# Kernel optimization log

Measured on AMD Instinct MI355X. Metric: run time of the kernel, lower is better.

The kernel has to match this reference:

```python
"""Two-layer bidirectional hybrid encoder trunk with parallel head groups.

Each layer is a pre-RMSNorm residual block modulated by a per-sequence conditioning
vector c (adaLN shift / scale / gate). One combined input projection feeds three
parallel token mixers that all read the same modulated input:
  A) LongNet-style dilated sliding-window attention with ALiBi; three (window, dilation)
     branches (128,1), (512,4), (2048,16) merged by their softmax denominators,
  B) PoolFormer-style multi-scale centred mean pooling (windows 2,4,8,16) minus identity,
     per-group linear map and per-channel scale,
  C) NATTEN-style 2-D neighbourhood attention over a (ROWS x 64) token grid with a learned
     2-D relative position bias.
Mixer outputs are concatenated over head groups and sent through one output projection,
then a conditioned SwiGLU FFN follows. A final RMSNorm closes the trunk.

Inputs: x (BATCH, SEQ, D_MODEL), c (BATCH, D_MODEL), per-layer stacked weights.
Output: (BATCH, SEQ, D_MODEL).
"""
import jax, jax.numpy as jnp
from jax import lax
import numpy as np

D_MODEL = 1024
BATCH = 8
SEQ = 4096
DEPTH = 2

HEAD_DIM = 64
N_HEADS_A = 6
N_HEADS_C = 6
WIDTH_A = N_HEADS_A * HEAD_DIM
WIDTH_C = N_HEADS_C * HEAD_DIM
WIDTH_B = D_MODEL - WIDTH_A - WIDTH_C
POOL_WINDOWS = (2, 4, 8, 16)
N_POOL_GROUPS = len(POOL_WINDOWS)
POOL_GROUP_DIM = WIDTH_B // N_POOL_GROUPS
DILATED_CONFIGS = ((128, 1), (512, 4), (2048, 16))
GRID_W = 64
NA_ROWS_MAX = 8
NA_COLS = 16
D_FF = -(-(8 * D_MODEL) // (3 * 256)) * 256
PROJ_WIDTH = 3 * WIDTH_A + WIDTH_B + 3 * WIDTH_C
EPS = 1e-6
NEG = -1e30


def rmsnorm(x, g):
    xf = x.astype(jnp.float32)
    y = xf * lax.rsqrt(jnp.mean(xf * xf, axis=-1, keepdims=True) + EPS)
    return (y * g.astype(jnp.float32)).astype(x.dtype)


def to_heads(a, n_heads):
    b, s, _ = a.shape
    return a.reshape(b, s, n_heads, HEAD_DIM).transpose(0, 2, 1, 3)


def from_heads(a):
    b, h, s, d = a.shape
    return a.transpose(0, 2, 1, 3).reshape(b, s, h * d)


def dilated_window_branch(q, k, v, slopes, window, dil):
    """Bidirectional dilated window: query t attends to t + j*dil, |j| <= window/(2*dil).
    Positions are regrouped by t mod dil so the pattern becomes a banded window of
    +-half positions inside each residue subsequence, evaluated on 3-block bands.
    Returns normalised output (B,H,S,hd) and log-sum-exp (B,H,S), both float32."""
    B, H, S, hd = q.shape
    half = window // (2 * dil)
    blk = half
    chunk = dil * blk
    L = -(-S // chunk) * chunk
    n = L // dil
    nb = n // blk

    def prep(a):
        a = jnp.pad(a, ((0, 0), (0, 0), (0, L - S), (0, 0)))
        a = a.reshape(B, H, n, dil, hd).transpose(0, 1, 3, 2, 4)
        return a.reshape(B, H, dil, nb, blk, hd)

    def band(a):
        z = jnp.zeros_like(a[:, :, :, :1])
        prev = jnp.concatenate([z, a[:, :, :, :-1]], axis=3)
        nxt = jnp.concatenate([a[:, :, :, 1:], z], axis=3)
        return jnp.concatenate([prev, a, nxt], axis=4)

    qb = prep(q)
    kn = band(prep(k))
    vn = band(prep(v))

    qi = jnp.arange(nb)[:, None] * blk + jnp.arange(blk)[None, :]
    ki = (jnp.arange(nb)[:, None] - 1) * blk + jnp.arange(3 * blk)[None, :]
    rel = ki[:, None, :] - qi[:, :, None]
    kpos = ki[None] * dil + jnp.arange(dil)[:, None, None]
    kvalid = (ki >= 0)[None] & (kpos < S)
    allowed = (jnp.abs(rel) <= half)[None] & kvalid[:, :, None, :]
    dist = (jnp.abs(rel) * dil).astype(jnp.float32)

    s = jnp.einsum('bhrnqd,bhrnkd->bhrnqk', qb, kn,
                   preferred_element_type=jnp.float32) * (hd ** -0.5)
    s = s - slopes[None, :, None, None, None, None] * dist[None, None, None]
    s = jnp.where(allowed[None, None], s, NEG)
    m = jnp.max(s, axis=-1, keepdims=True)
    p = jnp.exp(s - m)
    den = jnp.sum(p, axis=-1)
    o = jnp.einsum('bhrnqk,bhrnkd->bhrnqd', p.astype(v.dtype), vn,
                   preferred_element_type=jnp.float32) / den[..., None]
    lse = m[..., 0] + jnp.log(den)
    o = o.reshape(B, H, dil, n, hd).transpose(0, 1, 3, 2, 4).reshape(B, H, L, hd)[:, :, :S]
    lse = lse.reshape(B, H, dil, n).transpose(0, 1, 3, 2).reshape(B, H, L)[:, :, :S]
    return o, lse


def dilated_mixture_attention(q, k, v):
    """LongNet mixture of dilations: branch outputs weighted by their softmax denominators."""
    n_h = q.shape[1]
    slopes = 2.0 ** (-8.0 * (jnp.arange(n_h, dtype=jnp.float32) + 1.0) / n_h)
    outs, lses = [], []
    for window, dil in DILATED_CONFIGS:
        o, lse = dilated_window_branch(q, k, v, slopes, window, dil)
        outs.append(o)
        lses.append(lse)
    w = jax.nn.softmax(jnp.stack(lses, axis=0), axis=0)
    return jnp.sum(w[..., None] * jnp.stack(outs, axis=0), axis=0)


def neighbourhood_attention(q, k, v, rpb):
    """2-D neighbourhood attention on the (ROWS, GRID_W) grid; window min(8,ROWS) x 16,
    clamped inside the grid; key/value rows gathered per query row; rpb (H, 15, 31)."""
    B, H, S, hd = q.shape
    R = S // GRID_W
    wr = min(NA_ROWS_MAX, R)
    q = q.reshape(B, H, R, GRID_W, hd)
    k = k.reshape(B, H, R, GRID_W, hd)
    v = v.reshape(B, H, R, GRID_W, hd)
    rows = jnp.arange(R)
    rstart = jnp.clip(rows - wr // 2, 0, R - wr)
    krow = rstart[:, None] + jnp.arange(wr)[None, :]
    kg = k[:, :, krow]
    vg = v[:, :, krow]
    cols = jnp.arange(GRID_W)
    cstart = jnp.clip(cols - NA_COLS // 2, 0, GRID_W - NA_COLS)
    col_in = (cols[None, :] >= cstart[:, None]) & (cols[None, :] < cstart[:, None] + NA_COLS)
    s = jnp.einsum('bhrqd,bhrikd->bhrqik', q, kg,
                   preferred_element_type=jnp.float32) * (hd ** -0.5)
    dr = krow - rows[:, None] + (NA_ROWS_MAX - 1)
    dc = jnp.clip(cols[None, :] - cols[:, None] + NA_COLS - 1, 0, 2 * NA_COLS - 2)
    bias = rpb[:, dr[:, None, :, None], dc[None, :, None, :]]
    s = s + bias[None].astype(jnp.float32)
    s = jnp.where(col_in[:, None, :], s, NEG)
    p = jax.nn.softmax(s, axis=(-2, -1))
    o = jnp.einsum('bhrqik,bhrikd->bhrqd', p.astype(v.dtype), vg,
                   preferred_element_type=jnp.float32)
    return o.reshape(B, H, S, hd)


def multiscale_pool(u, w_pool, pool_scale):
    """Centred mean pooling (valid positions only) minus identity, per-group linear, per-channel scale.
    u: (B,S,WIDTH_B); w_pool: (G,gd,gd); pool_scale: (WIDTH_B,)."""
    B, S, _ = u.shape
    uf = u.astype(jnp.float32)
    csum = jnp.concatenate([jnp.zeros((B, 1, WIDTH_B), jnp.float32), jnp.cumsum(uf, axis=1)], axis=1)
    t = jnp.arange(S)
    outs = []
    for g, w in enumerate(POOL_WINDOWS):
        lo = jnp.clip(t - w // 2, 0, S - 1)
        hi = jnp.clip(t + w // 2 - 1, 0, S - 1)
        seg = csum[:, :, g * POOL_GROUP_DIM:(g + 1) * POOL_GROUP_DIM]
        tot = seg[:, hi + 1] - seg[:, lo]
        cnt = (hi - lo + 1).astype(jnp.float32)
        outs.append(tot / cnt[None, :, None])
    pooled = jnp.concatenate(outs, axis=-1) - uf
    pooled = pooled.reshape(B, S, N_POOL_GROUPS, POOL_GROUP_DIM)
    y = jnp.einsum('bsgc,gcd->bsgd', pooled, w_pool.astype(jnp.float32)).reshape(B, S, WIDTH_B)
    return y * pool_scale.astype(jnp.float32)


def setup_inputs(seed: int = 0) -> dict:
    key = jax.random.key(seed)
    ks = jax.random.split(key, 16)
    f32 = jnp.float32
    nrm = lambda k, shape, sc: jax.random.normal(k, shape, f32) * sc
    return {
        "x": nrm(ks[0], (BATCH, SEQ, D_MODEL), 1.0),
        "c": nrm(ks[1], (BATCH, D_MODEL), 1.0),
        "w_ada": nrm(ks[2], (DEPTH, D_MODEL, 6 * D_MODEL), D_MODEL ** -0.5),
        "b_ada": nrm(ks[3], (DEPTH, 6 * D_MODEL), 0.02),
        "norm_mix": 1.0 + nrm(ks[4], (DEPTH, D_MODEL), 0.05),
        "w_in": nrm(ks[5], (DEPTH, D_MODEL, PROJ_WIDTH), D_MODEL ** -0.5),
        "norm_a_out": 1.0 + nrm(ks[6], (DEPTH, WIDTH_A), 0.05),
        "norm_c_out": 1.0 + nrm(ks[7], (DEPTH, WIDTH_C), 0.05),
        "w_pool": nrm(ks[8], (DEPTH, N_POOL_GROUPS, POOL_GROUP_DIM, POOL_GROUP_DIM), POOL_GROUP_DIM ** -0.5),
        "pool_scale": 1.0 + nrm(ks[9], (DEPTH, WIDTH_B), 0.1),
        "rpb": nrm(ks[10], (DEPTH, N_HEADS_C, 2 * NA_ROWS_MAX - 1, 2 * NA_COLS - 1), 0.1),
        "w_out": nrm(ks[11], (DEPTH, D_MODEL, D_MODEL), D_MODEL ** -0.5),
        "norm_ffn": 1.0 + nrm(ks[12], (DEPTH, D_MODEL), 0.05),
        "w_ffn_in": nrm(ks[13], (DEPTH, D_MODEL, 2 * D_FF), D_MODEL ** -0.5),
        "w_ffn_out": nrm(ks[14], (DEPTH, D_FF, D_MODEL), D_FF ** -0.5),
        "norm_final": 1.0 + nrm(ks[15], (D_MODEL,), 0.05),
    }


def reference(x, c, w_ada, b_ada, norm_mix, w_in, norm_a_out, norm_c_out, w_pool,
              pool_scale, rpb, w_out, norm_ffn, w_ffn_in, w_ffn_out, norm_final):
    dt = x.dtype
    c_act = jax.nn.silu(c)
    splits = np.cumsum([WIDTH_A, WIDTH_A, WIDTH_A, WIDTH_B, WIDTH_C, WIDTH_C]).tolist()
    for l in range(DEPTH):
        mod = c_act @ w_ada[l] + b_ada[l]
        sh1, sc1, g1, sh2, sc2, g2 = jnp.split(mod, 6, axis=-1)

        h = rmsnorm(x, norm_mix[l]) * (1.0 + sc1[:, None]) + sh1[:, None]
        z = h @ w_in[l]
        qa, ka, va, ub, qc, kc, vc = jnp.split(z, splits, axis=-1)

        oa = dilated_mixture_attention(to_heads(qa, N_HEADS_A), to_heads(ka, N_HEADS_A),
                                       to_heads(va, N_HEADS_A))
        oa = rmsnorm(from_heads(oa), norm_a_out[l]).astype(dt)
        ob = multiscale_pool(ub, w_pool[l], pool_scale[l]).astype(dt)
        oc = neighbourhood_attention(to_heads(qc, N_HEADS_C), to_heads(kc, N_HEADS_C),
                                     to_heads(vc, N_HEADS_C), rpb[l])
        oc = rmsnorm(from_heads(oc), norm_c_out[l]).astype(dt)

        mix = jnp.concatenate([oa, ob, oc], axis=-1) @ w_out[l]
        x = x + g1[:, None] * mix

        h2 = rmsnorm(x, norm_ffn[l]) * (1.0 + sc2[:, None]) + sh2[:, None]
        gate, up = jnp.split(h2 @ w_ffn_in[l], 2, axis=-1)
        ffn = (jax.nn.silu(gate) * up) @ w_ffn_out[l]
        x = x + g2[:, None] * ffn
    return rmsnorm(x, norm_final)
```

## Files before the change

### kernel.hip

```cpp
#include <hip/hip_runtime.h>
#include <hip/hip_cooperative_groups.h>
#include <cstdio>
#include <cstdint>
namespace cg = cooperative_groups;
#ifndef MK_PER_PHASE
#define MK_PER_PHASE 0
#endif
namespace pg8 {
#define PG8_LAS __attribute__((address_space(3)))
typedef unsigned short bf16_t;
typedef short bf16x8 __attribute__((ext_vector_type(8)));
typedef float f32x4 __attribute__((ext_vector_type(4)));
typedef unsigned u32x4 __attribute__((ext_vector_type(4)));
constexpr int BM = 256, BK = 64, HALF = 128, HTB = HALF * BK * 2  , STAGE_BYTES = 8 * HTB, NXCD = 8, WGM = 8;

__host__ __device__ __forceinline__ int lds_byte(int r, int c) { const int st = (r >> 4) * 2 + (c >> 5), rr = r & 15, cc = c & 31, ob = rr * 64 + cc * 2; return st * 1024 + (ob ^ (((ob >> 9) & 1) << 5)); }
__host__ __device__ __forceinline__ void stage_rc(int b, int& R, int& C) { const int st = b / 1024, sb = b % 1024, swz = sb ^ (((sb >> 9) & 1) << 5); R = (st >> 1) * 16 + swz / 64; C = (st & 1) * 32 + (swz % 64) / 2; }
__host__ __device__ __forceinline__ int perm32(int rho) { const int n = rho >> 4, i = rho & 15; return 8 * (i >> 2) + 4 * n + (i & 3); }

struct Unit { int pm, pn; };
struct Gemm { const bf16_t* A; const bf16_t* Bt; int M, N, K; size_t agap; };

struct StaticOrder {
    int nM, nN, nwg, G, c;
    __host__ __device__ void init(int M, int N, int G_, int c_) { nM = M / BM; nN = N / BM; nwg = nM * nN; G = G_; c = c_; }
    __host__ __device__ bool next(int i, Unit& u) const {
        const long L = (long)i * G + c; if (L >= nwg) return false;
        int wgid = (int)L; { const int q = nwg / NXCD, r = nwg % NXCD, xcd = wgid % NXCD, off = wgid / NXCD; wgid = (xcd < r ? xcd * (q + 1) : r * (q + 1) + (xcd - r) * q) + off; }
        const int nig = WGM * nN, gid = wgid / nig, fm = gid * WGM, gsz = (nM - fm) < WGM ? (nM - fm) : WGM;
        u.pm = fm + ((wgid % nig) % gsz); u.pn = (wgid % nig) / gsz; return true;
    }
    __device__ __forceinline__ void a_ready(const Unit&) const {}
    __device__ __forceinline__ void done(const Unit&) const {}
};

__device__ __forceinline__ unsigned cvt_pk_bf16(float lo, float hi) { unsigned r; asm volatile("v_cvt_pk_bf16_f32 %0, %1, %2" : "=v"(r) : "v"(lo), "v"(hi)); return r; }
typedef float f32x2 __attribute__((ext_vector_type(2)));
typedef unsigned u32x2 __attribute__((ext_vector_type(2)));
__device__ __forceinline__ float silu_f(float g) { return g * __builtin_amdgcn_rcpf(1.0f + __builtin_amdgcn_exp2f(-1.4426950408889634f * g)); }
struct EpiZH {
    static constexpr bool PERM = true, AFTER_DRAIN = false;
    static constexpr size_t SEG = (size_t)6 * 4096 * 64, BLK = (size_t)14 << 20;
    bf16_t* Zh;
    __device__ __forceinline__ void operator()(const f32x4 (&acc)[2][2][4][2], const Unit& u, int wr, int wc, int fr, int fq) const {
        const int m0 = u.pm * BM, b = m0 >> 12, t0 = (m0 & 4095) + wr * 64 + fr;
#pragma unroll
        for (int bj = 0; bj < 2; ++bj) {
            const int colw = u.pn * BM + bj * HALF + wc * 32;
            bf16_t* dst; int ld; float qs = 1.0f;
            if (colw >= 1152 && colw < 1408) { dst = Zh + (size_t)b * BLK + 6 * SEG + (colw - 1152) + 8 * fq; ld = 256; }
            else { const int cc = colw < 1152 ? colw : colw - 1408, seg = (colw < 1152 ? 0 : 3) + cc / 384, rem = cc % 384, h = rem >> 6, d0 = rem & 63;
                   dst = Zh + (size_t)b * BLK + (size_t)seg * SEG + (size_t)h * 4096 * 64 + d0 + 8 * fq; ld = 64; qs = (seg == 0 || seg == 3) ? 0.125f * 1.4426950408889634f : 1.0f; }
#pragma unroll
            for (int ai = 0; ai < 2; ++ai)
#pragma unroll
                for (int m = 0; m < 4; ++m) { const f32x4 v0 = acc[ai][bj][m][0] * qs, v1 = acc[ai][bj][m][1] * qs;
                    u32x4 w; w.x = cvt_pk_bf16(v0[0], v0[1]); w.y = cvt_pk_bf16(v0[2], v0[3]); w.z = cvt_pk_bf16(v1[0], v1[1]); w.w = cvt_pk_bf16(v1[2], v1[3]);
                    *(u32x4*)(dst + (size_t)(t0 + ai * HALF + m * 16) * ld) = w; } }
    }
};
struct EpiSwiGLU {
    static constexpr bool PERM = true, AFTER_DRAIN = false;
    bf16_t* O; int ldc; size_t ogap;
    __device__ __forceinline__ void operator()(const f32x4 (&acc)[2][2][4][2], const Unit& u, int wr, int wc, int fr, int fq) const {
        const int row0 = u.pm * BM + wr * 64 + fr, col0 = u.pn * HALF + wc * 32 + 8 * fq;
#pragma unroll
        for (int ai = 0; ai < 2; ++ai)
#pragma unroll
            for (int m = 0; m < 4; ++m) { bf16_t* rowp = O + (size_t)(row0 + ai * HALF + m * 16) * ldc + (size_t)(u.pm >> 4) * ogap + col0;
                const f32x4 g0 = acc[ai][0][m][0], g1 = acc[ai][0][m][1], u0 = acc[ai][1][m][0], u1 = acc[ai][1][m][1];
                u32x4 w; w.x = cvt_pk_bf16(silu_f(g0[0]) * u0[0], silu_f(g0[1]) * u0[1]); w.y = cvt_pk_bf16(silu_f(g0[2]) * u0[2], silu_f(g0[3]) * u0[3]);
                w.z = cvt_pk_bf16(silu_f(g1[0]) * u1[0], silu_f(g1[1]) * u1[1]); w.w = cvt_pk_bf16(silu_f(g1[2]) * u1[2], silu_f(g1[3]) * u1[3]);
                *(u32x4*)rowp = w; }
    }
};
template <bool BASE_F32>
struct EpiResid {
    static constexpr bool PERM = true, AFTER_DRAIN = false;
    const void* base; bf16_t* out; const float* gate;
    __device__ __forceinline__ void operator()(const f32x4 (&acc)[2][2][4][2], const Unit& u, int wr, int wc, int fr, int fq) const {
        const int row0 = u.pm * BM + wr * 64 + fr, col0 = u.pn * BM + wc * 32 + 8 * fq;
        const float* gp = gate + (size_t)(u.pm >> 4) * 6144 + col0;
        f32x4 gv[2][2];
#pragma unroll
        for (int bj = 0; bj < 2; ++bj)
#pragma unroll
            for (int n = 0; n < 2; ++n) gv[bj][n] = *(const f32x4*)(gp + bj * HALF + n * 4);
        constexpr int MB = BASE_F32 ? 1 : 4;
#pragma unroll
        for (int ai = 0; ai < 2; ++ai)
#pragma unroll
            for (int mb = 0; mb < 4; mb += MB) {
                f32x4 bl[MB][2][2]; u32x4 bw[MB][2];
#pragma unroll
// ... 92 lines not shown
            PG8_LDB(B1, 0, 1); PG8_STAGE(PG8_SB(0, 0), b2, voffB);
            PG8_BAR; PG8_WAIT_L(0); PG8_MMA(0, 1, At, B1); PG8_BAR;
            PG8_LDA(At, 0, 1); PG8_STAGE(PG8_SA(0, 0), a2, voffA);
            PG8_BAR; PG8_WAIT_L(0); PG8_MMA(1, 0, At, B0); PG8_BAR; PG8_SCHED;
            PG8_STAGE(PG8_SB(0, 1), b2 + hstep, voffB);
            PG8_WAIT_V(6); PG8_BAR; PG8_MMA(1, 1, At, B1); PG8_BAR;
            PG8_LDB(B0, 1, 0); PG8_SCHED; PG8_LDA(At, 1, 0); PG8_STAGE(PG8_SA(0, 1), a2 + hstep, voffA);
            PG8_WAIT_L(8); PG8_BAR; PG8_WAIT_L(0); PG8_MMA(0, 0, At, B0); PG8_BAR; PG8_SCHED;
            PG8_LDB(B1, 1, 1); PG8_STAGE(PG8_SB(1, 0), b3, voffB);
            PG8_BAR; PG8_WAIT_L(0); PG8_MMA(0, 1, At, B1); PG8_BAR;
            PG8_LDA(At, 1, 1); PG8_STAGE(PG8_SA(1, 0), a3, voffA);
            PG8_BAR; PG8_WAIT_L(0); PG8_MMA(1, 0, At, B0); PG8_BAR; PG8_SCHED;
            PG8_STAGE(PG8_SB(1, 1), b3 + hstep, voffB);
            PG8_WAIT_V(6); PG8_BAR; PG8_MMA(1, 1, At, B1); PG8_BAR;
            }
        }
        if constexpr (ALIGN_EPI) { if (wr == 0) PG8_BAR; }
        if constexpr (!Epi::AFTER_DRAIN) { E(acc, cur, wr, wc, fr, fq); S.done(cur); }
        if (!has_next) break;
#pragma unroll
        for (int a = 0; a < 2; ++a)
#pragma unroll
            for (int b = 0; b < 2; ++b)
#pragma unroll
                for (int m = 0; m < 4; ++m)
#pragma unroll
                    for (int n = 0; n < 2; ++n) acc[a][b][m][n] = (f32x4){0.f, 0.f, 0.f, 0.f};
        cur = nxt; cA = nA; cB = nB; ++ui;
        if constexpr (ALIGN_EPI) { if (wr == 1) PG8_BAR; }
    }
// ... 31 lines not shown
constexpr size_t MiB = 1u << 20;
constexpr size_t WS_MOD = 0;
constexpr size_t WS_BAR = 512 * 1024;
constexpr size_t WS_W = 1 * MiB, W_LAYER = 24 * MiB;
constexpr size_t W_IN = 0, W_OUT = 5 * MiB, W_FI = 7 * MiB, W_FO = 18 * MiB;
constexpr size_t WS_H = 49 * MiB;
constexpr size_t WS_Z = 113 * MiB;
constexpr size_t BLK_E = (size_t)14 * MiB;
constexpr size_t ZSEG = (size_t)6 * 4096 * 64;
constexpr size_t UB_OFF_E = 6 * ZSEG;
constexpr size_t MIX_OFF_E = (size_t)10 * MiB;
constexpr size_t MIX_GAP_E = BLK_E - (size_t)4096 * 1024;
constexpr size_t ACT_GAP_E = BLK_E - (size_t)4096 * 2816;
constexpr size_t WS_OBR = 337 * MiB, OBR_STRIDE = 24 * MiB;
constexpr size_t WS_LSE = 433 * MiB;
constexpr size_t WS_X = 440 * MiB;
constexpr size_t WS_END = 504 * MiB;
static_assert(WS_Z + 8 * BLK_E * 2 <= WS_OBR && UB_OFF_E + (size_t)4096 * 256 <= MIX_OFF_E && MIX_OFF_E + (size_t)4096 * 1024 <= BLK_E && (size_t)4096 * 2816 <= BLK_E && W_FO + (size_t)DM * FF * 2 <= W_LAYER, "ws map");

__device__ __forceinline__ float wave_sum(float v) {
#pragma unroll
    for (int o = 1; o < 64; o <<= 1) v += __shfl_xor(v, o);
    return v;
}
__device__ __forceinline__ unsigned f2bf(float f) { unsigned u = __builtin_bit_cast(unsigned, f); return (u + 0x7fffu + ((u >> 16) & 1u)) >> 16; }
__device__ __forceinline__ unsigned pk2(float lo, float hi) { return f2bf(lo) | (f2bf(hi) << 16); }
__device__ __forceinline__ float bf_lo(unsigned w) { return __builtin_bit_cast(float, w << 16); }
__device__ __forceinline__ float bf_hi(unsigned w) { return __builtin_bit_cast(float, w & 0xffff0000u); }
#define LDS_WAIT() asm volatile("s_waitcnt lgkmcnt(0)" ::: "memory")

struct Args {
    const float *x, *c, *w_ada, *b_ada, *norm_mix, *w_in, *norm_a_out, *norm_c_out, *w_pool, *pool_scale, *rpb, *w_out, *norm_ffn, *w_ffn_in, *w_ffn_out, *norm_final;
    float* out; unsigned char* ws; int ph_lo, ph_hi;
};

template <bool SWG>
__device__ __forceinline__ void transpose_item(const float* W, int K, int N, bf16_t* WT, LAS float* scr, int item, int lane) {
    const int nblk = N / 32, kb = item / nblk, nb = item % nblk, k0 = 64 * kb, n0 = 32 * nb;
    int d0 = n0;
    if (SWG) { const int bj = n0 / FF, j = n0 % FF; d0 = 256 * (j / 128) + 128 * bj + (j % 128); }
    float tv[32];
#pragma unroll
    for (int i = 0; i < 32; ++i) tv[i] = W[(size_t)(k0 + 2 * i + (lane >> 5)) * N + n0 + (lane & 31)];
#pragma unroll
    for (int i = 0; i < 32; ++i) scr[(2 * i + (lane >> 5)) * 33 + (lane & 31)] = tv[i];
    LDS_WAIT();
    const int c = lane & 7;
#pragma unroll
    for (int j = 0; j < 4; ++j) { const int n = (lane >> 3) + 8 * j; const LAS float* s = scr + (8 * c) * 33 + n;
        u32x4 o; o.x = pk2(s[0 * 33], s[1 * 33]); o.y = pk2(s[2 * 33], s[3 * 33]); o.z = pk2(s[4 * 33], s[5 * 33]); o.w = pk2(s[6 * 33], s[7 * 33]);
        *(u32x4*)(WT + (size_t)(d0 + n) * K + k0 + 8 * c) = o; }
    LDS_WAIT();
}

__device__ __forceinline__ void phase_p0(const Args& a, LAS unsigned char* lds, int tid, int lane, int wave) {
    float* mod = (float*)(a.ws + WS_MOD);
    for (int item = blockIdx.x; item < 192; item += gridDim.x) {
        LAS float* sc = (LAS float*)lds;
        LAS float* red = (LAS float*)(lds + 32768);
        for (int i = tid; i < 8192; i += NTHR) { const float v = a.c[i]; sc[(i & 1023) * 8 + (i >> 10)] = v / (1.0f + __expf(-v)); }
        __syncthreads();
        const int l = item / 96, cb = item % 96, col = cb * 64 + lane;
        const float* wp = a.w_ada + (size_t)l * DM * 6144 + (size_t)(wave * 128) * 6144 + col;
        float acc0 = 0.f, acc1 = 0.f, acc2 = 0.f, acc3 = 0.f, acc4 = 0.f, acc5 = 0.f, acc6 = 0.f, acc7 = 0.f;
#pragma unroll 16
        for (int k = 0; k < 128; ++k) {
// ... 5 lines not shown
        red[(wave * 8 + 4) * 64 + lane] = acc4; red[(wave * 8 + 5) * 64 + lane] = acc5; red[(wave * 8 + 6) * 64 + lane] = acc6; red[(wave * 8 + 7) * 64 + lane] = acc7;
        __syncthreads();
        { const int b = wave; float s = 0.f;
#pragma unroll
          for (int w = 0; w < 8; ++w) s += red[(w * 8 + b) * 64 + lane];
          mod[((size_t)l * NB + b) * 6144 + col] = s + a.b_ada[(size_t)l * 6144 + col]; }
        __syncthreads();
    }
    LAS float* scr = (LAS float*)(lds + wave * 16384);
    const int gw = blockIdx.x * NWAVES + wave, NGW = gridDim.x * NWAVES;
    constexpr int I_IN = (DM / 64) * (PW / 32), I_OUT = (DM / 64) * (DM / 32), I_FI = (DM / 64) * (2 * FF / 32), I_FO = (FF / 64) * (DM / 32), I_L = I_IN + I_OUT + I_FI + I_FO;
    for (int it = gw; it < NLAYER * I_L; it += NGW) {
        const int l = it / I_L; int r = it % I_L;
        unsigned char* wl = a.ws + WS_W + (size_t)l * W_LAYER;
        if (r < I_IN) { transpose_item<false>(a.w_in + (size_t)l * DM * PW, DM, PW, (bf16_t*)(wl + W_IN), scr, r, lane); continue; } r -= I_IN;
        if (r < I_OUT) { transpose_item<false>(a.w_out + (size_t)l * DM * DM, DM, DM, (bf16_t*)(wl + W_OUT), scr, r, lane); continue; } r -= I_OUT;
        if (r < I_FI) { transpose_item<true>(a.w_ffn_in + (size_t)l * DM * 2 * FF, DM, 2 * FF, (bf16_t*)(wl + W_FI), scr, r, lane); continue; } r -= I_FI;
        transpose_item<false>(a.w_ffn_out + (size_t)l * FF * DM, FF, DM, (bf16_t*)(wl + W_FO), scr, r, lane);
    }
}

template <bool FINAL>
__device__ __forceinline__ void norm_rows(const float* X, const float* g, const float* sc, const float* sh, bf16_t* H, float* outF, int gw, int NGW, int lane) {
    for (int cj = 0; 16 * (gw + NGW * (cj >> 3)) < MTOK; ++cj) {
        const int m = 16 * (gw + NGW * (cj >> 3)) + 2 * (cj & 7);
        const f32x4* xr = (const f32x4*)(X + (size_t)m * DM) + lane;
        f32x4 v[2][4]; float s0 = 0.f, s1 = 0.f;
#pragma unroll
        for (int j = 0; j < 4; ++j) { v[0][j] = xr[64 * j]; v[1][j] = xr[256 + 64 * j]; }
#pragma unroll
        for (int j = 0; j < 4; ++j) { s0 += (v[0][j][0] * v[0][j][0] + v[0][j][1] * v[0][j][1]) + (v[0][j][2] * v[0][j][2] + v[0][j][3] * v[0][j][3]);
// ... 95 lines not shown
#pragma unroll
              for (int e = 0; e < 4; ++e) { av[e] = US(tt + e + 8 + hw); bv[e] = US(tt + e + 8 - hw); cv[e] = US(tt + e + 8);
                  const int t = t0 + tt + e; int lo = t - hw; if (lo < 0) lo = 0; int hi = t + hw - 1; if (hi > SEQ - 1) hi = SEQ - 1; ic[e] = __builtin_amdgcn_rcpf((float)(hi - lo + 1)); }
#pragma unroll
              for (int e = 0; e < 4; ++e) { *(LAS bf16_t*)(plb + (tt + e) * PLP + c * 2) = (bf16_t)f2bf(s * ic[e] - cv[e]); s += av[e] - bv[e]; } } }
        LDS_BARRIER();
        {
          const LAS unsigned char* ap = plb + (32 * mt + r) * PLP + (mg * 64 + 8 * hh) * 2;
          const LAS unsigned char* bp = wt + (mg * 64 + r) * WTP + (8 * hh) * 2;
          f32x16 y0, y1;
#pragma unroll
          for (int i = 0; i < 16; ++i) { y0[i] = 0.f; y1[i] = 0.f; }
#pragma unroll
          for (int s4 = 0; s4 < 4; ++s4) { const bf16x8 af = *(const LAS bf16x8*)(ap + 32 * s4), b0 = *(const LAS bf16x8*)(bp + 32 * s4), b1 = *(const LAS bf16x8*)(bp + 32 * WTP + 32 * s4);
              y0 = __builtin_amdgcn_mfma_f32_32x32x16_bf16(af, b0, y0, 0, 0, 0); y1 = __builtin_amdgcn_mfma_f32_32x32x16_bf16(af, b1, y1, 0, 0, 0); }
          bf16_t* op = MIX + (size_t)b * BLK_E + (size_t)(t0 + 32 * mt + 4 * hh) * DM + 384 + mg * 64 + r;
#pragma unroll
          for (int i = 0; i < 16; ++i) { const int tk = (i & 3) + 8 * (i >> 2); op[(size_t)tk * DM] = (bf16_t)f2bf(y0[i] * psc0); op[(size_t)tk * DM + 32] = (bf16_t)f2bf(y1[i] * psc1); } }
    }
#undef US
#undef POOL_LOAD
    __syncthreads();
}

constexpr int VP = 144;
constexpr int KT_OFF = 0, VT_OFF = 384 * VP, RPB_OFF = 2 * 384 * VP, QT_OFF = 121856;
static_assert(RPB_OFF + 6 * 15 * 31 * 4 <= QT_OFF && QT_OFF + 256 * VP <= LDS_XB_OFF, "attention LDS map");
constexpr int BT_OFF = LDS_XB_OFF + 128;
static_assert(BT_OFF + 192 * 4 <= LDS_BYTES, "bias table");
struct PassDesc { int mode, b, h, ls, res, i0, r0, sub; };
#define D_KRLO(d_) rstart_of((d_).r0)
// ... 130 lines not shown
    int s_lo = NST, s_hi = 0;
#pragma unroll
    for (int st = 0; st < NST; ++st) { bool act;
        if (MODE == 0) { const int jb_ = d.i0 - 64 + 32 * (wave + st); act = !(jb_ + 31 < 0 || jb_ >= L.n); }
        else { const int kr_ = D_KRLO(d) + 6 * d.sub + st; act = !(kr_ > D_KRHI(d) || kr_ < wlo || kr_ > whi); }
        if (act) { s_lo = st < s_lo ? st : s_lo; s_hi = st + 1; } }
#pragma unroll 1
    for (int st = s_lo; st < s_hi; st += 2) {
        if (st + 1 < s_hi) attn_step<MODE, 2>(d, L, lds, rpbl, m, l, o0, o1, wave, lane, st);
        else attn_step<MODE, 1>(d, L, lds, rpbl, m, l, o0, o1, wave, lane, st);
    }
}
__device__ __forceinline__ void attn_final(const Args& a, const PassDesc& d, float m, float l, const f32x16& o0, const f32x16& o1, int wave, int lane) {
    const int hh = lane >> 5, tq = pass_qtok(d, wave, lane);
    const float lt = l + __shfl_xor(l, 32), inv = 1.0f / lt;
    const int slot = d.mode == 0 ? (d.ls >> 1) : 3;
    bf16_t* op = (bf16_t*)(a.ws + WS_OBR + (size_t)slot * OBR_STRIDE) + ((size_t)d.b * SEQ + tq) * 384 + d.h * 64 + 4 * hh;
#pragma unroll
    for (int g4 = 0; g4 < 4; ++g4) {
        u32x2 w0, w1; w0.x = pk2(o0[4 * g4] * inv, o0[4 * g4 + 1] * inv); w0.y = pk2(o0[4 * g4 + 2] * inv, o0[4 * g4 + 3] * inv);
        w1.x = pk2(o1[4 * g4] * inv, o1[4 * g4 + 1] * inv); w1.y = pk2(o1[4 * g4 + 2] * inv, o1[4 * g4 + 3] * inv);
        *(u32x2*)(op + 8 * g4) = w0; *(u32x2*)(op + 32 + 8 * g4) = w1; }
    if (d.mode == 0 && hh == 0) ((float*)(a.ws + WS_LSE))[((size_t)(d.ls >> 1) * MTOK + (size_t)d.b * SEQ + tq) * 6 + d.h] = (m + __log2f(lt)) * LN2;
}

__device__ __forceinline__ void phase_mix(const Args& a, int l, LAS unsigned char* lds, int tid, int lane, int wave, int vb) {
    pool_phase(a, l, lds, tid, vb);
    LAS float* rpbl = (LAS float*)(lds + RPB_OFF);
    for (int i = tid; i < 6 * 15 * 31; i += NTHR) rpbl[i] = a.rpb[(size_t)l * 2790 + i] * LOG2E;
    const bf16_t* Z = (const bf16_t*)(a.ws + WS_Z);
    const int G = gridDim.x, bx = vb;
    const int nA = (G == 256) ? 9 : (bx < NA_UNITS ? (NA_UNITS - bx + G - 1) / G : 0), nC = (G == 256) ? 3 : (bx < NC_UNITS ? (NC_UNITS - bx + G - 1) / G : 0), npass = nA + 2 * nC;
    PassDesc cur, nxt; u32x4 kr[6], vr[6]; bf16x8 qc[4];
    float m = -1e30f, lsum = 0.f; f32x16 o0, o1;
#pragma unroll
    for (int i = 0; i < 16; ++i) { o0[i] = 0.f; o1[i] = 0.f; }
    get_pass(0, nA, cur, vb); nxt = cur;
// ... 9 lines not shown
        if (cur.mode == 0 || cur.sub == 0) { m = -1e30f; lsum = 0.f;
#pragma unroll
            for (int i = 0; i < 16; ++i) { o0[i] = 0.f; o1[i] = 0.f; } }
        if (cur.mode == 0) attn_compute<0>(cur, lds, rpbl, m, lsum, o0, o1, wave, lane);
        else attn_compute<1>(cur, lds, rpbl, m, lsum, o0, o1, wave, lane);
        if (cur.mode == 0 || cur.sub == 1) attn_final(a, cur, m, lsum, o0, o1, wave, lane);
        cur = nxt;
    }
    __syncthreads();
}

__device__ __forceinline__ void phase_combine(const Args& a, int l, int lane, int gw, int NGW) {
    const bf16_t* __restrict__ OB = (const bf16_t*)(a.ws + WS_OBR); const float* __restrict__ LSE = (const float*)(a.ws + WS_LSE); bf16_t* __restrict__ MIX = (bf16_t*)(a.ws + WS_Z) + MIX_OFF_E;
    constexpr size_t OS = OBR_STRIDE / 2; constexpr int NT = 4;
    const bool act = lane < 48; const int ch = act ? 8 * lane : 0, hd = ch >> 6;
    float ga[8], gc[8];
    { const f32x4 a0 = *(const f32x4*)(a.norm_a_out + l * 384 + ch), a1 = *(const f32x4*)(a.norm_a_out + l * 384 + ch + 4), c0 = *(const f32x4*)(a.norm_c_out + l * 384 + ch), c1 = *(const f32x4*)(a.norm_c_out + l * 384 + ch + 4);
#pragma unroll
      for (int e = 0; e < 4; ++e) { ga[e] = a0[e]; ga[4 + e] = a1[e]; gc[e] = c0[e]; gc[4 + e] = c1[e]; } }
    for (int cj = 0; 16 * (gw + NGW * (cj >> 2)) < MTOK; ++cj) {
        const int tok0 = 16 * (gw + NGW * (cj >> 2)) + NT * (cj & 3);
        u32x4 w[NT][4]; float ls[NT][3];
#pragma unroll
        for (int t = 0; t < NT; ++t) { const size_t tok = tok0 + t;
#pragma unroll
            for (int br = 0; br < 4; ++br) w[t][br] = *(const u32x4*)(OB + br * OS + tok * 384 + ch);
#pragma unroll
            for (int br = 0; br < 3; ++br) ls[t][br] = LSE[((size_t)br * MTOK + tok) * 6 + hd]; }
#pragma unroll
        for (int t = 0; t < NT; ++t) { const size_t tok = tok0 + t;
            const float l0 = ls[t][0], l1 = ls[t][1], l2 = ls[t][2];
            const float mx = fmaxf(l0, fmaxf(l1, l2)), e0 = __expf(l0 - mx), e1 = __expf(l1 - mx), e2 = __expf(l2 - mx), inv = 1.0f / (e0 + e1 + e2);
            float va[8], vc[8]; float ssa = 0.f, ssc = 0.f;
#pragma unroll
            for (int e = 0; e < 4; ++e) { const unsigned w0 = w[t][0][e], w1 = w[t][1][e], w2 = w[t][2][e], w3 = w[t][3][e];
                va[2 * e] = (e0 * bf_lo(w0) + e1 * bf_lo(w1) + e2 * bf_lo(w2)) * inv; va[2 * e + 1] = (e0 * bf_hi(w0) + e1 * bf_hi(w1) + e2 * bf_hi(w2)) * inv;
                vc[2 * e] = bf_lo(w3); vc[2 * e + 1] = bf_hi(w3);
                ssa += va[2 * e] * va[2 * e] + va[2 * e + 1] * va[2 * e + 1]; ssc += vc[2 * e] * vc[2 * e] + vc[2 * e + 1] * vc[2 * e + 1]; }
            if (!act) { ssa = 0.f; ssc = 0.f; }
            const float ra = 1.0f / sqrtf(wave_sum(ssa) * (1.0f / 384.0f) + EPS), rc = 1.0f / sqrtf(wave_sum(ssc) * (1.0f / 384.0f) + EPS);
            if (act) { u32x4 oa, oc;
#pragma unroll
                for (int e = 0; e < 4; ++e) { oa[e] = pk2(va[2 * e] * ra * ga[2 * e], va[2 * e + 1] * ra * ga[2 * e + 1]); oc[e] = pk2(vc[2 * e] * rc * gc[2 * e], vc[2 * e + 1] * rc * gc[2 * e + 1]); }
                bf16_t* mp = MIX + (tok >> 12) * BLK_E + (tok & 4095) * DM + ch; *(u32x4*)mp = oa; *(u32x4*)(mp + 640) = oc; } }
    }
}

#define XB_TMO      128
#define XB_XCNT(j)  (256  + 64 * (j))
#define XB_XSUB(j)  (1280 + 64 * (j))
#define XB_XGEN(j)  (2304 + 64 * (j))
#define XB_TOP      3328
#define XB_TOPGEN   3392
#define XCD_BAR_WORDS 3456
#define XB_SPIN_CAP (1u << 18)

__device__ __forceinline__ unsigned xb_ld(unsigned* p)              { return __hip_atomic_load(p, __ATOMIC_RELAXED, __HIP_MEMORY_SCOPE_AGENT); }
__device__ __forceinline__ unsigned xb_add(unsigned* p, unsigned v) { return __hip_atomic_fetch_add(p, v, __ATOMIC_RELAXED, __HIP_MEMORY_SCOPE_AGENT); }
__device__ __forceinline__ unsigned xb_xcc_id() { return (unsigned)__builtin_amdgcn_s_getreg((3 << 11) | 20) & 0xFu; }
// ... 82 lines not shown
constexpr unsigned REPM = REP_MASK;
constexpr unsigned PHM = PH_MASK;
constexpr int N_PHASES = 18;
__global__ void __launch_bounds__(NTHR, 2) fwd_mega(Args a) {
    extern __shared__ __attribute__((aligned(16))) unsigned char lds_raw[];
    LAS unsigned char* lds = (LAS unsigned char*)lds_raw;
    const int n_it = (a.ph_hi - a.ph_lo) * (REPM ? 2 : 1);
    volatile LAS unsigned* xst = (volatile LAS unsigned*)(lds + LDS_XB_OFF);
    if (threadIdx.x < 4) xst[threadIdx.x] = 0u;
    __syncthreads();
    if (a.ph_lo < 0) cg::this_grid().sync();
    const XcdBarrier xbar = xcd_barrier_post((unsigned*)(a.ws + WS_BAR), xst);
    for (int it = 0; it < n_it; ++it) {
        const int ph = a.ph_lo + (REPM ? (it >> 1) : it);
        if (REPM && (it & 1) && !((ph >= 1 && ph < N_PHASES - 1 && ((REPM >> ((ph - 1) & 7)) & 1u)) || (ph == 0 && (REPM & 0x100u)))) continue;
        const bool dummy = REPM && (it & 1);
        if (it == 1) xcd_barrier(xbar);
        const bool regular = it >= 1 && __builtin_amdgcn_readfirstlane((int)xst[3]) != 0;
        if (it > 1) { if (regular) xcd_barrier_local(xbar); else xcd_barrier(xbar); }
        const int vb = regular ? __builtin_amdgcn_readfirstlane((int)(xst[2] * 8u + xbar.x)) : (int)blockIdx.x;
        int tid = threadIdx.x; asm volatile("" : "+v"(tid));
        const int lane = tid & 63, wave = __builtin_amdgcn_readfirstlane(tid >> 6);
        const int NGW = gridDim.x * NWAVES, gw = (gridDim.x == 256) ? 256 * (vb & 7) + 8 * (vb >> 3) + wave : vb * NWAVES + wave;
        if (ph == 0) { if (PHM & 1) phase_p0(a, lds, tid, lane, wave); continue; }
        if (ph == N_PHASES - 1) { if (PHM & 2) norm_rows_bf<true>((const bf16_t*)(a.ws + WS_X), a.norm_final, nullptr, nullptr, nullptr, a.out, gw, NGW, lane); continue; }
        const int l = (ph - 1) >> 3, k = (ph - 1) & 7;
        const float* modl = (const float*)(a.ws + WS_MOD) + (size_t)l * NB * 6144;
        bf16_t* H = (bf16_t*)(a.ws + WS_H); bf16_t* Z = (bf16_t*)(a.ws + WS_Z); bf16_t* MIX = (bf16_t*)(a.ws + WS_Z) + MIX_OFF_E; bf16_t* ACT = (bf16_t*)(a.ws + WS_Z);
        const unsigned char* wl = a.ws + WS_W + (size_t)l * W_LAYER;
        bf16_t* XS = (bf16_t*)(a.ws + WS_X);
        if (k == 0) { if (PHM & 4) { if (l == 0) norm_rows<false>(a.x, a.norm_mix + l * DM, modl + 1024, modl, H, nullptr, gw, NGW, lane);
                                         else norm_rows_bf<false>(XS, a.norm_mix + l * DM, modl + 1024, modl, H, nullptr, gw, NGW, lane); } }
        else if (k == 1) { if (PHM & 8) { pg8::Gemm g{H, (const bf16_t*)(wl + W_IN), MTOK, PW, DM, 0}; pg8::StaticOrder S; S.init(MTOK, PW, gridDim.x, vb);
            pg8::EpiZH E{Z}; pg8::gemm_phase<pg8::EpiZH, pg8::StaticOrder, true, true>(lds, g, S, E, tid); } }
        else if (k == 2) { if (PHM & 16) phase_mix(a, l, lds, tid, lane, wave, vb); }
        else if (k == 3) { if (PHM & 32) phase_combine(a, l, lane, gw, NGW); }
        else if (k == 4) { if (PHM & 64) { pg8::Gemm g{MIX, (const bf16_t*)(wl + W_OUT), MTOK, DM, DM, MIX_GAP_E}; pg8::StaticOrder S; S.init(MTOK, DM, gridDim.x, vb);
            if (l == 0) { pg8::EpiResid<true> E{a.x, dummy ? (bf16_t*)(a.ws + 337 * MiB) : XS, modl + 2048}; pg8::gemm_phase<pg8::EpiResid<true>, pg8::StaticOrder, true, true>(lds, g, S, E, tid); }
            else { pg8::EpiResid<false> E{XS, XS, modl + 2048}; pg8::gemm_phase<pg8::EpiResid<false>, pg8::StaticOrder, true, true>(lds, g, S, E, tid); } } }
        else if (k == 5) { if (PHM & 128) norm_rows_bf<false>(XS, a.norm_ffn + l * DM, modl + 4096, modl + 3072, H, nullptr, gw, NGW, lane); }
        else if (k == 6) { if (PHM & 256) { pg8::Gemm g{H, (const bf16_t*)(wl + W_FI), MTOK, 2 * FF, DM, 0}; pg8::StaticOrder S; S.init(MTOK, 2 * FF, gridDim.x, vb);
            pg8::EpiSwiGLU E{ACT, FF, ACT_GAP_E}; pg8::gemm_phase<pg8::EpiSwiGLU, pg8::StaticOrder, true, true>(lds, g, S, E, tid); } }
        else { if (PHM & 512) { pg8::Gemm g{ACT, (const bf16_t*)(wl + W_FO), MTOK, DM, FF, ACT_GAP_E}; pg8::StaticOrder S; S.init(MTOK, DM, gridDim.x, vb);
            pg8::EpiResid<false> E{XS, dummy ? (bf16_t*)(a.ws + 337 * MiB) : XS, modl + 5120}; pg8::gemm_phase<pg8::EpiResid<false>, pg8::StaticOrder, true, true>(lds, g, S, E, tid); } }
    }
}

extern "C" void kernel_launch(void* const* d_in, const int* in_sizes, int n_in, void* d_out, int out_size, void* d_ws, size_t ws_size, hipStream_t stream) {
    static int grid = 0;
    if (grid == 0) {
        if (n_in != 16 || out_size != MTOK * DM || ws_size < WS_END) { fprintf(stderr, "kernel_launch: unexpected shapes (n_in %d out %d ws %zu)\n", n_in, out_size, ws_size); grid = -1; return; }
        int dev = 0, cus = 0, per_cu = 0;
        hipGetDevice(&dev); hipDeviceGetAttribute(&cus, hipDeviceAttributeMultiprocessorCount, dev);
        if (hipFuncSetAttribute((const void*)fwd_mega, hipFuncAttributeMaxDynamicSharedMemorySize, LDS_BYTES) != hipSuccess) { fprintf(stderr, "kernel_launch: hipFuncSetAttribute failed\n"); grid = -1; return; }
        if (hipOccupancyMaxActiveBlocksPerMultiprocessor(&per_cu, (const void*)fwd_mega, NTHR, LDS_BYTES) != hipSuccess || per_cu < 1) { fprintf(stderr, "kernel_launch: occupancy query says %d\n", per_cu); per_cu = 1; }
        (void)hipGetLastError();
        grid = cus * (per_cu > 1 ? 1 : per_cu);
    }
    if (grid < 0) return;
// ... 17 lines not shown
```

Baseline: 1.933 ms.

## Fold mixer-C RMSNorm into output projection via row rescale and weight gain

The neighbourhood-attention branch now writes its output straight into the MIX buffer and records per-head sums of squares, instead of staging it in a separate buffer for the combine phase to normalise. The RMSNorm gain is folded into the transposed w_out rows, which are also reordered so the C channels come first in K. The per-row rsqrt scale is applied to the accumulator midway through the K loop, once the C-channel K-tiles are done. This removes one branch's loads and stores and its norm work from the combine phase. The cost is extra logic in the GEMM loop plus reliance on the K-ordering and timing of the mid-loop rescale; the dummy-output replay path for the residual epilogues is also removed.

New measurement: 1.926 ms, median of 2. About the same (-0.3%).

```diff
diff --git a/kernel.hip b/kernel.hip
--- a/kernel.hip
+++ b/kernel.hip
@@ -38,7 +38,7 @@
 typedef float f32x2 __attribute__((ext_vector_type(2)));
 typedef unsigned u32x2 __attribute__((ext_vector_type(2)));
 __device__ __forceinline__ float silu_f(float g) { return g * __builtin_amdgcn_rcpf(1.0f + __builtin_amdgcn_exp2f(-1.4426950408889634f * g)); }
-struct EpiZH {
+struct EpiZH { static constexpr bool KSCALE = false;
     static constexpr bool PERM = true, AFTER_DRAIN = false;
     static constexpr size_t SEG = (size_t)6 * 4096 * 64, BLK = (size_t)14 << 20;
     bf16_t* Zh;
@@ -59,7 +59,7 @@
                     *(u32x4*)(dst + (size_t)(t0 + ai * HALF + m * 16) * ld) = w; } }
     }
 };
-struct EpiSwiGLU {
+struct EpiSwiGLU { static constexpr bool KSCALE = false;
     static constexpr bool PERM = true, AFTER_DRAIN = false;
     bf16_t* O; int ldc; size_t ogap;
     __device__ __forceinline__ void operator()(const f32x4 (&acc)[2][2][4][2], const Unit& u, int wr, int wc, int fr, int fq) const {
@@ -74,10 +74,26 @@
                 *(u32x4*)rowp = w; }
     }
 };
-template <bool BASE_F32>
+template <bool BASE_F32, bool KSC = false>
 struct EpiResid {
-    static constexpr bool PERM = true, AFTER_DRAIN = false;
-    const void* base; bf16_t* out; const float* gate;
+    static constexpr bool PERM = true, AFTER_DRAIN = false, KSCALE = KSC;
+    const void* base; bf16_t* out; const float* gate; const float* ssc;
+    __device__ __forceinline__ void kscale(f32x4 (&acc)[2][2][4][2], const Unit& u, int wr, int fr) const {
+        const int fr_ = (int)(__builtin_amdgcn_mbcnt_hi(~0u, __builtin_amdgcn_mbcnt_lo(~0u, 0u)) & 15u);
+        (void)fr;
+        const unsigned off0 = (unsigned)(u.pm * BM + wr * 64 + fr_) * 24u;
+#pragma unroll
+        for (int ai = 0; ai < 2; ++ai)
+#pragma unroll
+            for (int m = 0; m < 4; ++m) { const char* sp = (const char*)ssc + (off0 + (unsigned)((ai * HALF + m * 16) * 24));
+                const f32x2 s0 = *(const f32x2*)sp, s1 = *(const f32x2*)(sp + 8), s2 = *(const f32x2*)(sp + 16);
+                const float f = __builtin_amdgcn_rsqf(((s0.x + s0.y) + (s1.x + s1.y) + (s2.x + s2.y)) * (1.0f / 384.0f) + 1e-6f);
+#pragma unroll
+                for (int bj = 0; bj < 2; ++bj)
+#pragma unroll
+                    for (int n = 0; n < 2; ++n) acc[ai][bj][m][n] *= f;
+                __builtin_amdgcn_sched_barrier(0); }
+    }
     __device__ __forceinline__ void operator()(const f32x4 (&acc)[2][2][4][2], const Unit& u, int wr, int wc, int fr, int fq) const {
         const int row0 = u.pm * BM + wr * 64 + fr, col0 = u.pn * BM + wc * 32 + 8 * fq;
         const float* gp = gate + (size_t)(u.pm >> 4) * 6144 + col0;
@@ -200,6 +216,7 @@
             PG8_STAGE(PG8_SB(1, 1), b3 + hstep, voffB);
             PG8_WAIT_V(6); PG8_BAR; PG8_MMA(1, 1, At, B1); PG8_BAR;
             }
+            if constexpr (Epi::KSCALE) { if (t == 4) E.kscale(acc, cur, wr, fr); }
         }
         if constexpr (ALIGN_EPI) { if (wr == 0) PG8_BAR; }
         if constexpr (!Epi::AFTER_DRAIN) { E(acc, cur, wr, wc, fr, fq); S.done(cur); }
@@ -261,6 +278,7 @@
 constexpr size_t ACT_GAP_E = BLK_E - (size_t)4096 * 2816;
 constexpr size_t WS_OBR = 337 * MiB, OBR_STRIDE = 24 * MiB;
 constexpr size_t WS_LSE = 433 * MiB;
+constexpr size_t WS_SSC = 435 * MiB + 256 * 1024;
 constexpr size_t WS_X = 440 * MiB;
 constexpr size_t WS_END = 504 * MiB;
 static_assert(WS_Z + 8 * BLK_E * 2 <= WS_OBR && UB_OFF_E + (size_t)4096 * 256 <= MIX_OFF_E && MIX_OFF_E + (size_t)4096 * 1024 <= BLK_E && (size_t)4096 * 2816 <= BLK_E && W_FO + (size_t)DM * FF * 2 <= W_LAYER, "ws map");
@@ -281,8 +299,8 @@
     float* out; unsigned char* ws; int ph_lo, ph_hi;
 };
 
-template <bool SWG>
-__device__ __forceinline__ void transpose_item(const float* W, int K, int N, bf16_t* WT, LAS float* scr, int item, int lane) {
+template <bool SWG, bool ROT = false>
+__device__ __forceinline__ void transpose_item(const float* W, int K, int N, bf16_t* WT, LAS float* scr, int item, int lane, const float* gsc = nullptr) {
     const int nblk = N / 32, kb = item / nblk, nb = item % nblk, k0 = 64 * kb, n0 = 32 * nb;
     int d0 = n0;
     if (SWG) { const int bj = n0 / FF, j = n0 % FF; d0 = 256 * (j / 128) + 128 * bj + (j % 128); }
@@ -290,13 +308,13 @@
 #pragma unroll
     for (int i = 0; i < 32; ++i) tv[i] = W[(size_t)(k0 + 2 * i + (lane >> 5)) * N + n0 + (lane & 31)];
 #pragma unroll
-    for (int i = 0; i < 32; ++i) scr[(2 * i + (lane >> 5)) * 33 + (lane & 31)] = tv[i];
+    for (int i = 0; i < 32; ++i) { float v = tv[i]; if (ROT && k0 >= 640) v *= gsc[k0 - 640 + 2 * i + (lane >> 5)]; scr[(2 * i + (lane >> 5)) * 33 + (lane & 31)] = v; }
     LDS_WAIT();
     const int c = lane & 7;
 #pragma unroll
     for (int j = 0; j < 4; ++j) { const int n = (lane >> 3) + 8 * j; const LAS float* s = scr + (8 * c) * 33 + n;
         u32x4 o; o.x = pk2(s[0 * 33], s[1 * 33]); o.y = pk2(s[2 * 33], s[3 * 33]); o.z = pk2(s[4 * 33], s[5 * 33]); o.w = pk2(s[6 * 33], s[7 * 33]);
-        *(u32x4*)(WT + (size_t)(d0 + n) * K + k0 + 8 * c) = o; }
+        *(u32x4*)(WT + (size_t)(d0 + n) * K + (ROT ? (k0 < 640 ? k0 + 384 : k0 - 640) : k0) + 8 * c) = o; }
     LDS_WAIT();
 }
 
@@ -332,7 +350,7 @@
         const int l = it / I_L; int r = it % I_L;
         unsigned char* wl = a.ws + WS_W + (size_t)l * W_LAYER;
         if (r < I_IN) { transpose_item<false>(a.w_in + (size_t)l * DM * PW, DM, PW, (bf16_t*)(wl + W_IN), scr, r, lane); continue; } r -= I_IN;
-        if (r < I_OUT) { transpose_item<false>(a.w_out + (size_t)l * DM * DM, DM, DM, (bf16_t*)(wl + W_OUT), scr, r, lane); continue; } r -= I_OUT;
+        if (r < I_OUT) { transpose_item<false, true>(a.w_out + (size_t)l * DM * DM, DM, DM, (bf16_t*)(wl + W_OUT), scr, r, lane, a.norm_c_out + l * 384); continue; } r -= I_OUT;
         if (r < I_FI) { transpose_item<true>(a.w_ffn_in + (size_t)l * DM * 2 * FF, DM, 2 * FF, (bf16_t*)(wl + W_FI), scr, r, lane); continue; } r -= I_FI;
         transpose_item<false>(a.w_ffn_out + (size_t)l * FF * DM, FF, DM, (bf16_t*)(wl + W_FO), scr, r, lane);
     }
@@ -458,7 +476,7 @@
 #pragma unroll
           for (int s4 = 0; s4 < 4; ++s4) { const bf16x8 af = *(const LAS bf16x8*)(ap + 32 * s4), b0 = *(const LAS bf16x8*)(bp + 32 * s4), b1 = *(const LAS bf16x8*)(bp + 32 * WTP + 32 * s4);
               y0 = __builtin_amdgcn_mfma_f32_32x32x16_bf16(af, b0, y0, 0, 0, 0); y1 = __builtin_amdgcn_mfma_f32_32x32x16_bf16(af, b1, y1, 0, 0, 0); }
-          bf16_t* op = MIX + (size_t)b * BLK_E + (size_t)(t0 + 32 * mt + 4 * hh) * DM + 384 + mg * 64 + r;
+          bf16_t* op = MIX + (size_t)b * BLK_E + (size_t)(t0 + 32 * mt + 4 * hh) * DM + 768 + mg * 64 + r;
 #pragma unroll
           for (int i = 0; i < 16; ++i) { const int tk = (i & 3) + 8 * (i >> 2); op[(size_t)tk * DM] = (bf16_t)f2bf(y0[i] * psc0); op[(size_t)tk * DM + 32] = (bf16_t)f2bf(y1[i] * psc1); } }
     }
@@ -619,13 +637,17 @@
 __device__ __forceinline__ void attn_final(const Args& a, const PassDesc& d, float m, float l, const f32x16& o0, const f32x16& o1, int wave, int lane) {
     const int hh = lane >> 5, tq = pass_qtok(d, wave, lane);
     const float lt = l + __shfl_xor(l, 32), inv = 1.0f / lt;
-    const int slot = d.mode == 0 ? (d.ls >> 1) : 3;
-    bf16_t* op = (bf16_t*)(a.ws + WS_OBR + (size_t)slot * OBR_STRIDE) + ((size_t)d.b * SEQ + tq) * 384 + d.h * 64 + 4 * hh;
+    bf16_t* op = d.mode == 0 ? (bf16_t*)(a.ws + WS_OBR + (size_t)(d.ls >> 1) * OBR_STRIDE) + ((size_t)d.b * SEQ + tq) * 384 + d.h * 64 + 4 * hh
+                             : (bf16_t*)(a.ws + WS_Z) + MIX_OFF_E + (size_t)d.b * BLK_E + (size_t)tq * DM + d.h * 64 + 4 * hh;
+    float ss = 0.f;
 #pragma unroll
     for (int g4 = 0; g4 < 4; ++g4) {
         u32x2 w0, w1; w0.x = pk2(o0[4 * g4] * inv, o0[4 * g4 + 1] * inv); w0.y = pk2(o0[4 * g4 + 2] * inv, o0[4 * g4 + 3] * inv);
         w1.x = pk2(o1[4 * g4] * inv, o1[4 * g4 + 1] * inv); w1.y = pk2(o1[4 * g4 + 2] * inv, o1[4 * g4 + 3] * inv);
+        ss += (bf_lo(w0.x) * bf_lo(w0.x) + bf_hi(w0.x) * bf_hi(w0.x)) + (bf_lo(w0.y) * bf_lo(w0.y) + bf_hi(w0.y) * bf_hi(w0.y));
+        ss += (bf_lo(w1.x) * bf_lo(w1.x) + bf_hi(w1.x) * bf_hi(w1.x)) + (bf_lo(w1.y) * bf_lo(w1.y) + bf_hi(w1.y) * bf_hi(w1.y));
         *(u32x2*)(op + 8 * g4) = w0; *(u32x2*)(op + 32 + 8 * g4) = w1; }
+    if (d.mode == 1) { ss += __shfl_xor(ss, 32); if (hh == 0) ((float*)(a.ws + WS_SSC))[((size_t)d.b * SEQ + tq) * 6 + d.h] = ss; }
     if (d.mode == 0 && hh == 0) ((float*)(a.ws + WS_LSE))[((size_t)(d.ls >> 1) * MTOK + (size_t)d.b * SEQ + tq) * 6 + d.h] = (m + __log2f(lt)) * LN2;
 }
 
@@ -665,35 +687,34 @@
     const bf16_t* __restrict__ OB = (const bf16_t*)(a.ws + WS_OBR); const float* __restrict__ LSE = (const float*)(a.ws + WS_LSE); bf16_t* __restrict__ MIX = (bf16_t*)(a.ws + WS_Z) + MIX_OFF_E;
     constexpr size_t OS = OBR_STRIDE / 2; constexpr int NT = 4;
     const bool act = lane < 48; const int ch = act ? 8 * lane : 0, hd = ch >> 6;
-    float ga[8], gc[8];
-    { const f32x4 a0 = *(const f32x4*)(a.norm_a_out + l * 384 + ch), a1 = *(const f32x4*)(a.norm_a_out + l * 384 + ch + 4), c0 = *(const f32x4*)(a.norm_c_out + l * 384 + ch), c1 = *(const f32x4*)(a.norm_c_out + l * 384 + ch + 4);
-#pragma unroll
-      for (int e = 0; e < 4; ++e) { ga[e] = a0[e]; ga[4 + e] = a1[e]; gc[e] = c0[e]; gc[4 + e] = c1[e]; } }
+    float ga[8];
+    { const f32x4 a0 = *(const f32x4*)(a.norm_a_out + l * 384 + ch), a1 = *(const f32x4*)(a.norm_a_out + l * 384 + ch + 4);
+#pragma unroll
+      for (int e = 0; e < 4; ++e) { ga[e] = a0[e]; ga[4 + e] = a1[e]; } }
     for (int cj = 0; 16 * (gw + NGW * (cj >> 2)) < MTOK; ++cj) {
         const int tok0 = 16 * (gw + NGW * (cj >> 2)) + NT * (cj & 3);
-        u32x4 w[NT][4]; float ls[NT][3];
+        u32x4 w[NT][3]; float ls[NT][3];
 #pragma unroll
         for (int t = 0; t < NT; ++t) { const size_t tok = tok0 + t;
 #pragma unroll
-            for (int br = 0; br < 4; ++br) w[t][br] = *(const u32x4*)(OB + br * OS + tok * 384 + ch);
+            for (int br = 0; br < 3; ++br) w[t][br] = *(const u32x4*)(OB + br * OS + tok * 384 + ch);
 #pragma unroll
             for (int br = 0; br < 3; ++br) ls[t][br] = LSE[((size_t)br * MTOK + tok) * 6 + hd]; }
 #pragma unroll
         for (int t = 0; t < NT; ++t) { const size_t tok = tok0 + t;
             const float l0 = ls[t][0], l1 = ls[t][1], l2 = ls[t][2];
             const float mx = fmaxf(l0, fmaxf(l1, l2)), e0 = __expf(l0 - mx), e1 = __expf(l1 - mx), e2 = __expf(l2 - mx), inv = 1.0f / (e0 + e1 + e2);
-            float va[8], vc[8]; float ssa = 0.f, ssc = 0.f;
-#pragma unroll
-            for (int e = 0; e < 4; ++e) { const unsigned w0 = w[t][0][e], w1 = w[t][1][e], w2 = w[t][2][e], w3 = w[t][3][e];
+            float va[8]; float ssa = 0.f;
+#pragma unroll
+            for (int e = 0; e < 4; ++e) { const unsigned w0 = w[t][0][e], w1 = w[t][1][e], w2 = w[t][2][e];
                 va[2 * e] = (e0 * bf_lo(w0) + e1 * bf_lo(w1) + e2 * bf_lo(w2)) * inv; va[2 * e + 1] = (e0 * bf_hi(w0) + e1 * bf_hi(w1) + e2 * bf_hi(w2)) * inv;
-                vc[2 * e] = bf_lo(w3); vc[2 * e + 1] = bf_hi(w3);
-                ssa += va[2 * e] * va[2 * e] + va[2 * e + 1] * va[2 * e + 1]; ssc += vc[2 * e] * vc[2 * e] + vc[2 * e + 1] * vc[2 * e + 1]; }
-            if (!act) { ssa = 0.f; ssc = 0.f; }
-            const float ra = 1.0f / sqrtf(wave_sum(ssa) * (1.0f / 384.0f) + EPS), rc = 1.0f / sqrtf(wave_sum(ssc) * (1.0f / 384.0f) + EPS);
-            if (act) { u32x4 oa, oc;
-#pragma unroll
-                for (int e = 0; e < 4; ++e) { oa[e] = pk2(va[2 * e] * ra * ga[2 * e], va[2 * e + 1] * ra * ga[2 * e + 1]); oc[e] = pk2(vc[2 * e] * rc * gc[2 * e], vc[2 * e + 1] * rc * gc[2 * e + 1]); }
-                bf16_t* mp = MIX + (tok >> 12) * BLK_E + (tok & 4095) * DM + ch; *(u32x4*)mp = oa; *(u32x4*)(mp + 640) = oc; } }
+                ssa += va[2 * e] * va[2 * e] + va[2 * e + 1] * va[2 * e + 1]; }
+            if (!act) ssa = 0.f;
+            const float ra = 1.0f / sqrtf(wave_sum(ssa) * (1.0f / 384.0f) + EPS);
+            if (act) { u32x4 oa;
+#pragma unroll
+                for (int e = 0; e < 4; ++e) oa[e] = pk2(va[2 * e] * ra * ga[2 * e], va[2 * e + 1] * ra * ga[2 * e + 1]);
+                *(u32x4*)(MIX + (tok >> 12) * BLK_E + (tok & 4095) * DM + 384 + ch) = oa; } }
     }
 }
 
@@ -806,7 +827,6 @@
     for (int it = 0; it < n_it; ++it) {
         const int ph = a.ph_lo + (REPM ? (it >> 1) : it);
         if (REPM && (it & 1) && !((ph >= 1 && ph < N_PHASES - 1 && ((REPM >> ((ph - 1) & 7)) & 1u)) || (ph == 0 && (REPM & 0x100u)))) continue;
-        const bool dummy = REPM && (it & 1);
         if (it == 1) xcd_barrier(xbar);
         const bool regular = it >= 1 && __builtin_amdgcn_readfirstlane((int)xst[3]) != 0;
         if (it > 1) { if (regular) xcd_barrier_local(xbar); else xcd_barrier(xbar); }
@@ -828,13 +848,13 @@
         else if (k == 2) { if (PHM & 16) phase_mix(a, l, lds, tid, lane, wave, vb); }
         else if (k == 3) { if (PHM & 32) phase_combine(a, l, lane, gw, NGW); }
         else if (k == 4) { if (PHM & 64) { pg8::Gemm g{MIX, (const bf16_t*)(wl + W_OUT), MTOK, DM, DM, MIX_GAP_E}; pg8::StaticOrder S; S.init(MTOK, DM, gridDim.x, vb);
-            if (l == 0) { pg8::EpiResid<true> E{a.x, dummy ? (bf16_t*)(a.ws + 337 * MiB) : XS, modl + 2048}; pg8::gemm_phase<pg8::EpiResid<true>, pg8::StaticOrder, true, true>(lds, g, S, E, tid); }
-            else { pg8::EpiResid<false> E{XS, XS, modl + 2048}; pg8::gemm_phase<pg8::EpiResid<false>, pg8::StaticOrder, true, true>(lds, g, S, E, tid); } } }
+            if (l == 0) { pg8::EpiResid<true, true> E{a.x, XS, modl + 2048, (const float*)(a.ws + WS_SSC)}; pg8::gemm_phase<pg8::EpiResid<true, true>, pg8::StaticOrder, true, true>(lds, g, S, E, tid); }
+            else { pg8::EpiResid<false, true> E{XS, XS, modl + 2048, (const float*)(a.ws + WS_SSC)}; pg8::gemm_phase<pg8::EpiResid<false, true>, pg8::StaticOrder, true, true>(lds, g, S, E, tid); } } }
         else if (k == 5) { if (PHM & 128) norm_rows_bf<false>(XS, a.norm_ffn + l * DM, modl + 4096, modl + 3072, H, nullptr, gw, NGW, lane); }
         else if (k == 6) { if (PHM & 256) { pg8::Gemm g{H, (const bf16_t*)(wl + W_FI), MTOK, 2 * FF, DM, 0}; pg8::StaticOrder S; S.init(MTOK, 2 * FF, gridDim.x, vb);
             pg8::EpiSwiGLU E{ACT, FF, ACT_GAP_E}; pg8::gemm_phase<pg8::EpiSwiGLU, pg8::StaticOrder, true, true>(lds, g, S, E, tid); } }
         else { if (PHM & 512) { pg8::Gemm g{ACT, (const bf16_t*)(wl + W_FO), MTOK, DM, FF, ACT_GAP_E}; pg8::StaticOrder S; S.init(MTOK, DM, gridDim.x, vb);
-            pg8::EpiResid<false> E{XS, dummy ? (bf16_t*)(a.ws + 337 * MiB) : XS, modl + 5120}; pg8::gemm_phase<pg8::EpiResid<false>, pg8::StaticOrder, true, true>(lds, g, S, E, tid); } }
+            pg8::EpiResid<false> E{XS, XS, modl + 5120, nullptr}; pg8::gemm_phase<pg8::EpiResid<false>, pg8::StaticOrder, true, true>(lds, g, S, E, tid); } }
     }
 }
 
```
